# Performance work log

Measured on AMD Instinct MI355X. Metric: run time of the kernel, lower is better.

The kernel has to match this reference:

```python
import math, functools
import jax, jax.numpy as jnp
from jax import lax
import numpy as np

D_MODEL = 1024
BATCH = 8
SEQ = 8192
DEPTH = 2

GRID_W = 64
CTX_LEN = 256
N_EVEN = (DEPTH + 1) // 2
N_ODD = DEPTH // 2
N_MOD = 6
NORM_EPS = 1e-6

RWKV_HEADS = 8
RWKV_HEAD_DIM = 64
RWKV_WIDTH = RWKV_HEADS * RWKV_HEAD_DIM
DECAY_LORA = 64
ICLR_LORA = 64
GATE_LORA = 128
RWKV_GN_EPS = 64e-5
RWKV_SPLITS = (RWKV_WIDTH, RWKV_WIDTH, RWKV_WIDTH, DECAY_LORA, DECAY_LORA, ICLR_LORA, ICLR_LORA, GATE_LORA)
RWKV_COLS = sum(RWKV_SPLITS)

SSD_HEADS = 8
SSD_HEAD_DIM = 64
SSD_WIDTH = SSD_HEADS * SSD_HEAD_DIM
SSD_GROUPS = 2
SSD_STATE = 128
SSD_CONV = 3
SSD_CHUNK = 128
SSD_XBC = SSD_WIDTH + 2 * SSD_GROUPS * SSD_STATE
SSD_SPLITS = (SSD_WIDTH, SSD_XBC, SSD_HEADS, SSD_HEADS)
SSD_COLS = sum(SSD_SPLITS)

EVEN_IN = RWKV_COLS + SSD_COLS
MIX_WIDTH = RWKV_WIDTH + SSD_WIDTH

RET_HEADS = 8
RET_QK_DIM = 128
RET_V_DIM = 256
RET_CHUNK = 128
RET_V = RET_HEADS * RET_V_DIM
RET_SPLITS = (RET_HEADS * RET_QK_DIM, RET_HEADS * RET_QK_DIM, RET_V, RET_V)
RET_IN = sum(RET_SPLITS)
ROPE_BASE = 10000.0

D_FF = 2816
FFN_CONV = 3


def split_last(x, sizes):
    return jnp.split(x, np.cumsum(sizes)[:-1].tolist(), axis=-1)


def to_heads(t, n_heads):
    return t.reshape(t.shape[:-1] + (n_heads, t.shape[-1] // n_heads))


def rms_norm(x, g=None, eps=NORM_EPS):
    xf = x.astype(jnp.float32)
    y = xf * lax.rsqrt(jnp.mean(xf * xf, axis=-1, keepdims=True) + eps)
    if g is not None:
        y = y * g.astype(jnp.float32)
    return y.astype(x.dtype)


def modulate(h, shift, scale):
    return h * (1 + scale) + shift


def depthwise_conv_seq(x, w, b):
    k = w.shape[0]
    y = lax.conv_general_dilated(x, w[:, None, :], (1,), [(k // 2, k // 2)],
                                 dimension_numbers=('NWC', 'WIO', 'NWC'), feature_group_count=x.shape[-1])
    return y + b


def depthwise_conv_grid(x, w, b):
    bsz, t, ch = x.shape
    rows = t // GRID_W
    k = w.shape[0]
    y = lax.conv_general_dilated(x.reshape(bsz, rows, GRID_W, ch), w[:, :, None, :], (1, 1),
                                 [(k // 2, k // 2), (k // 2, k // 2)],
                                 dimension_numbers=('NHWC', 'HWIO', 'NHWC'), feature_group_count=ch)
    return y.reshape(bsz, t, ch) + b


def token_shift_bidir(u, mu_prev, mu_next):
    prev = jnp.pad(u, ((0, 0), (1, 0), (0, 0)))[:, :-1]
    nxt = jnp.pad(u, ((0, 0), (0, 1), (0, 0)))[:, 1:]
    return u + mu_prev * (prev - u) + mu_next * (nxt - u)


def rope_2d(x):
    t, dk = x.shape[1], x.shape[-1]
    n = dk // 4
    pos = jnp.arange(t)
    row = (pos // GRID_W).astype(jnp.float32)
    col = (pos % GRID_W).astype(jnp.float32)
    inv = ROPE_BASE ** (-jnp.arange(n, dtype=jnp.float32) / n)
    ang = jnp.concatenate([row[:, None] * inv, col[:, None] * inv], axis=-1)[:, None, :]
    cos, sin = jnp.cos(ang).astype(x.dtype), jnp.sin(ang).astype(x.dtype)
    x1, x2 = jnp.split(x, 2, axis=-1)
    return jnp.concatenate([x1 * cos - x2 * sin, x2 * cos + x1 * sin], axis=-1)


def run_bidirectional(scan_f, scan_b, ctx_f, ctx_b, lat_f, lat_b, state0):
    flip = lambda ts: tuple(jnp.flip(t, 1) for t in ts)
    yc_f, sc_f = scan_f(*ctx_f, state0)
    yl_f, _ = scan_f(*lat_f, sc_f)
    yc_b, sc_b = scan_b(*flip(ctx_b), state0)
    yl_b, _ = scan_b(*flip(lat_b), sc_b)
    return yc_f + jnp.flip(yc_b, 1), yl_f + jnp.flip(yl_b, 1)


def rwkv7_scan(r, decay, k, v, a, b, s0):
    def step(s, inp):
        r_t, w_t, k_t, v_t, a_t, b_t = inp
        sa = jnp.einsum('bhvk,bhk->bhv', s, a_t)
        s = s * w_t[:, :, None, :] + sa[..., None] * b_t[:, :, None, :] + v_t[..., None] * k_t[:, :, None, :]
        return s, jnp.einsum('bhvk,bhk->bhv', s, r_t)
    xs = tuple(jnp.moveaxis(t.astype(jnp.float32), 1, 0) for t in (r, decay, k, v, a, b))
    s, ys = lax.scan(step, s0.astype(jnp.float32), xs)
    return jnp.moveaxis(ys, 0, 1), s


def ssd_scan(x, dt, bm, cm, h0, A):
    f32 = jnp.float32
    bsz, t, nh, hp = x.shape
    ng, ns = bm.shape[2], bm.shape[3]
    hg = nh // ng
    L = SSD_CHUNK
    nc = t // L
    x = x.astype(f32).reshape(bsz, nc, L, ng, hg, hp)
    dt = dt.astype(f32).reshape(bsz, nc, L, ng, hg)
    bm = bm.astype(f32).reshape(bsz, nc, L, ng, ns)
    cm = cm.astype(f32).reshape(bsz, nc, L, ng, ns)
    cs = jnp.cumsum(dt * A.astype(f32).reshape(ng, hg), axis=2)
    xdt = x * dt[..., None]
    causal = jnp.tril(jnp.ones((L, L), bool))[:, :, None, None]
    seg = cs[:, :, :, None] - cs[:, :, None, :]
    decay = jnp.exp(jnp.where(causal, seg, -jnp.inf))
    cb = jnp.einsum('bclgn,bcsgn->bclsg', cm, bm)
    y = jnp.einsum('bclsg,bclsgh,bcsghp->bclghp', cb, decay, xdt)
    states = jnp.einsum('bcsgn,bcsgh,bcsghp->bcghpn', bm, jnp.exp(cs[:, :, -1:] - cs), xdt)
    def step(h, inp):
        s_c, a_c = inp
        return a_c[..., None, None] * h + s_c, h
    h_t, h_prev = lax.scan(step, h0.astype(f32).reshape(bsz, ng, hg, hp, ns),
                           (jnp.moveaxis(states, 1, 0), jnp.moveaxis(jnp.exp(cs[:, :, -1]), 1, 0)))
    h_prev = jnp.moveaxis(h_prev, 0, 1)
    y = y + jnp.einsum('bclgn,bcghpn,bclgh->bclghp', cm, h_prev, jnp.exp(cs))
    return y.reshape(bsz, t, nh, hp), h_t.reshape(bsz, nh, hp, ns)


def retention_scan(q, k, v, s0, log_gamma):
    f32 = jnp.float32
    bsz, t, nh, dk = q.shape
    dv = v.shape[-1]
    L = RET_CHUNK
    nc = t // L
    q = q.astype(f32).reshape(bsz, nc, L, nh, dk)
    k = k.astype(f32).reshape(bsz, nc, L, nh, dk)
    v = v.astype(f32).reshape(bsz, nc, L, nh, dv)
    lg = log_gamma.astype(f32)
    pos = jnp.arange(L, dtype=f32)
    rel = pos[:, None] - pos[None, :]
    inner = jnp.where(rel[..., None] >= 0, jnp.exp(jnp.maximum(rel, 0.0)[..., None] * lg), 0.0)
    scores = jnp.einsum('bclhd,bcshd->bclsh', q, k) * inner
    y = jnp.einsum('bclsh,bcshe->bclhe', scores, v)
    k_end = k * jnp.exp((L - 1 - pos)[:, None] * lg)[:, :, None]
    states = jnp.einsum('bcshd,bcshe->bchde', k_end, v)
    chunk_decay = jnp.exp(L * lg)[:, None, None]
    def step(s, s_c):
        return chunk_decay * s + s_c, s
    s_t, s_prev = lax.scan(step, s0.astype(f32), jnp.moveaxis(states, 1, 0))
    s_prev = jnp.moveaxis(s_prev, 0, 1)
    q_dec = q * jnp.exp((pos + 1)[:, None] * lg)[:, :, None]
    y = y + jnp.einsum('bclhd,bchde->bclhe', q_dec, s_prev)
    return y.reshape(bsz, t, nh, dv), s_t


def even_features(h, p):
    f32 = jnp.float32
    proj = h @ p['w_in']
    rw = token_shift_bidir(proj[..., :RWKV_COLS], p['mu_prev'], p['mu_next'])
    r, k, v, wd_f, wd_b, ad_f, ad_b, gd = split_last(rw, RWKV_SPLITS)
    rh, vh, kh = to_heads(r, RWKV_HEADS), to_heads(v, RWKV_HEADS), to_heads(k, RWKV_HEADS)
    kk = to_heads(k * p['k_k'], RWKV_HEADS).astype(f32)
    kk = kk / jnp.maximum(jnp.sqrt(jnp.sum(kk * kk, axis=-1, keepdims=True)), 1e-12)
    def direction(wd, ad, w0, w2, a0, a2):
        logw = (-jax.nn.softplus(-(w0 + jnp.tanh(wd) @ w2)) - 0.5).astype(f32)
        iclr = jax.nn.sigmoid(a0 + ad @ a2)
        k_dir = to_heads(k * (1 + (iclr - 1) * p['k_a']), RWKV_HEADS)
        iclr = to_heads(iclr, RWKV_HEADS)
        return (rh, to_heads(jnp.exp(-jnp.exp(logw)), RWKV_HEADS), k_dir, vh, -kk, kk * iclr)
    rw_f = direction(wd_f, ad_f, p['w0_f'], p['w2_f'], p['a0_f'], p['a2_f'])
    rw_b = direction(wd_b, ad_b, p['w0_b'], p['w2_b'], p['a0_b'], p['a2_b'])
    bonus = jnp.sum(rh * kh * p['r_k'], axis=-1, keepdims=True) * vh
    gate = jax.nn.sigmoid(gd) @ p['g2']
    z, xbc, dtr_f, dtr_b = split_last(proj[..., RWKV_COLS:], SSD_SPLITS)
    xbc = jax.nn.silu(depthwise_conv_seq(xbc, p['conv_w'], p['conv_b']))
    xs, bm, cm = split_last(xbc, (SSD_WIDTH, SSD_GROUPS * SSD_STATE, SSD_GROUPS * SSD_STATE))
    xs = to_heads(xs, SSD_HEADS)
    bm = to_heads(bm, SSD_GROUPS)
    cm = to_heads(cm, SSD_GROUPS)
    dt_f = jax.nn.softplus(dtr_f + p['dt_bias_f'])
    dt_b = jax.nn.softplus(dtr_b + p['dt_bias_b'])
    return {'rwkv_f': rw_f, 'rwkv_b': rw_b, 'bonus': bonus, 'gate': gate, 'z': z, 'xs': xs,
            'ssd_f': (xs, dt_f, bm, cm), 'ssd_b': (xs, dt_b, bm, cm)}


def even_mixer(hc, hx, p, need_ctx):
    f32 = jnp.float32
    fc, fx = even_features(hc, p), even_features(hx, p)
    bsz = hx.shape[0]
    s0 = jnp.zeros((bsz, RWKV_HEADS, RWKV_HEAD_DIM, RWKV_HEAD_DIM), f32)
    rk_c, rk_x = run_bidirectional(rwkv7_scan, rwkv7_scan, fc['rwkv_f'], fc['rwkv_b'],
                                   fx['rwkv_f'], fx['rwkv_b'], s0)
    h0 = jnp.zeros((bsz, SSD_HEADS, SSD_HEAD_DIM, SSD_STATE), f32)
    scan_f = functools.partial(ssd_scan, A=-jnp.exp(p['A_log_f'].astype(f32)))
    scan_b = functools.partial(ssd_scan, A=-jnp.exp(p['A_log_b'].astype(f32)))
    sd_c, sd_x = run_bidirectional(scan_f, scan_b, fc['ssd_f'], fc['ssd_b'], fx['ssd_f'], fx['ssd_b'], h0)

    def finish(f, y_rk, y_sd, dtype):
        mean = jnp.mean(y_rk, axis=-1, keepdims=True)
        var = jnp.var(y_rk, axis=-1, keepdims=True)
        y_rk = (y_rk - mean) * lax.rsqrt(var + RWKV_GN_EPS)
        y_rk = y_rk * p['ln_w'].reshape(RWKV_HEADS, RWKV_HEAD_DIM) + p['ln_b'].reshape(RWKV_HEADS, RWKV_HEAD_DIM)
        y_rk = (y_rk + f['bonus']).reshape(y_rk.shape[:-2] + (RWKV_WIDTH,)) * f['gate']
        y_sd = y_sd + p['D'][:, None] * f['xs']
        y_sd = rms_norm(y_sd.reshape(y_sd.shape[:-2] + (SSD_WIDTH,)) * jax.nn.silu(f['z']), p['norm_w'])
        return jnp.concatenate([y_rk, y_sd], axis=-1).astype(dtype) @ p['w_out']

    yx = finish(fx, rk_x, sd_x, hx.dtype)
# ... rest of the reference not shown
```

## Files before the change

kernel.hip:

```cpp
#include <hip/hip_runtime.h>
#include <hip/hip_cooperative_groups.h>
#include <cstdio>
namespace cg = cooperative_groups;

typedef unsigned short u16;
using bf16x8 = __attribute__((ext_vector_type(8))) short;
using f32x4 = __attribute__((ext_vector_type(4))) float;
using u32x4 = __attribute__((ext_vector_type(4))) unsigned int;

#define NTOK 67584
#define NCTX 2048
#define NLAT 65536
#define PW 3472
#define LDS_BYTES 147456
#define HALF_LDS 73728
#define LTID ((int)(TT & 255))
#define VBID ((int)(blockIdx.x * 2 + (TT >> 8)))
__device__ __forceinline__ int opaque_tid() { int t = threadIdx.x; asm volatile("" : "+v"(t)); return t; }
#define VGRID ((int)(gridDim.x * 2))

enum { I_X = 0, I_C, I_CTX, I_CCTX, I_MODW, I_MODB, I_N1G, I_N2G, I_FUP, I_FCW, I_FCB, I_FDN,
       I_EVIN, I_MUP, I_MUN, I_W0F, I_W0B, I_W2F, I_W2B, I_A0F, I_A0B, I_A2F, I_A2B, I_G2, I_KK, I_KA, I_RK,
       I_LNW, I_LNB, I_SCW, I_SCB, I_DTBF, I_DTBB, I_ALF, I_ALB, I_SD, I_SNW, I_EVOUT, I_RIN, I_L2F, I_L2B, I_ROUT, I_FNG, N_IN };

// ... 732 lines not shown
#pragma unroll
    for (int u = 0; u < 4; ++u) { sv[u] = *sptr(u); tv[u] = totof(u); }
#pragma unroll 1
    for (int j0 = 0; j0 < 64; j0 += 4) {
      f32x4 sn[4]; float tn[4];
#pragma unroll
      for (int u = 0; u < 4; ++u) {
        const int jn = j0 + 4 + u;
        const int jc = jn < 66 ? jn : 65;
        sn[u] = *sptr(jc); tn[u] = totof(jc);
      }
#pragma unroll
      for (int u = 0; u < 4; ++u) {
        *sptr(j0 + u) = hh;
        hh = hh * __expf(tv[u]) + sv[u];
      }
#pragma unroll
      for (int u = 0; u < 4; ++u) { sv[u] = sn[u]; tv[u] = tn[u]; }
    }
#pragma unroll
    for (int u = 0; u < 2; ++u) {
      *sptr(64 + u) = hh;
      hh = hh * __expf(tv[u]) + sv[u];
    }
  }
}

__device__ __forceinline__ void phase_ssd_out(const Params& p, char* smem) {
  const int TT = opaque_tid();
  u16* P = (u16*)(p.ws + O_P);
  const float* dtb = (const float*)(p.ws + O_DT); const float* csb = (const float*)(p.ws + O_CS);
  const float* states = (const float*)(p.ws + O_STATES);
  const float* cw = p.in[I_SCW]; const float* cb = p.in[I_SCB];
  const u16* X = (const u16*)((const char*)p.out + DO_HX);
  u16* Cs = (u16*)smem;
  u16* Bs = Cs + 64 * 136;
  u16* Gs = Bs; u16* Hs = Bs + 64 * 136;
  u16* XT = Bs + 128 * 136;
  float* csf = (float*)(XT + 64 * 136);
  float* csbk = csf + 128; float* dtf = csbk + 128; float* dtbk = dtf + 128;
  const int tid = LTID, lane = tid & 63, wave = tid >> 6;
  for (int vb = VBID; vb < 528 * 16; vb += VGRID) {
    const int lh = vb & 1, h = (vb >> 1) & 7, cidx = vb >> 4, g = h >> 2;
    const int mb = cidx * 128;
    f32x4 hv[2][8];
#pragma unroll
    for (int d = 0; d < 2; ++d) {
      const float* hp = states + (((size_t)d * 528 + cidx) * 8 + h) * 8192;
#pragma unroll
      for (int i = 0; i < 8; ++i) { int item = tid + i * 256; hv[d][i] = *(const f32x4*)(hp + (item >> 5) * 128 + (item & 31) * 4); }
    }
    __syncthreads();
    if (tid < 128) {
      size_t o0 = ((size_t)0 * NTOK + mb + tid) * 8 + h, o1 = ((size_t)1 * NTOK + mb + tid) * 8 + h;
      csf[tid] = csb[o0]; csbk[tid] = csb[o1]; dtf[tid] = dtb[o0]; dtbk[tid] = dtb[o1];
    }
#pragma unroll
    for (int i = 0; i < 4; ++i) {
      int item = tid + i * 256; int cg = item & 15, l = item >> 4;
      *(u32x4*)(Cs + l * 136 + cg * 8) = *(const u32x4*)(X + (size_t)(mb + lh * 64 + l) * 1024 + 768 + g * 128 + cg * 8);
    }
#pragma unroll
    for (int i = 0; i < 8; ++i) {
      int item = tid + i * 256; int cg = item & 15, sidx = item >> 4;
      *(u32x4*)(Bs + sidx * 136 + cg * 8) = *(const u32x4*)(X + (size_t)(mb + sidx) * 1024 + 512 + g * 128 + cg * 8);
    }
#pragma unroll
    for (int i = 0; i < 2; ++i) {
      int item = tid + i * 256; int lp = item & 63, cg = item >> 6;
      int l0 = 2 * lp;
      const u16* xp = X + (size_t)(mb + l0) * 1024 + h * 64 + cg * 8;
      u32x4 x0 = *(const u32x4*)xp, x1 = *(const u32x4*)(xp + 1024);
#pragma unroll
      for (int e = 0; e < 4; ++e) {
        *(unsigned*)(XT + (cg * 8 + 2 * e) * 136 + l0) = (x0[e] & 0xffffu) | (x1[e] << 16);
        *(unsigned*)(XT + (cg * 8 + 2 * e + 1) * 136 + l0) = (x0[e] >> 16) | (x1[e] & 0xffff0000u);
      }
    }
    __syncthreads();
    f32x4 cbacc[8];
#pragma unroll
    for (int t = 0; t < 8; ++t) cbacc[t] = (f32x4){0, 0, 0, 0};
#pragma unroll 1
    for (int kk = 0; kk < 128; kk += 32) {
      bf16x8 af = ldfrag(Cs, 136, wave * 16, kk, lane);
#pragma unroll
      for (int t = 0; t < 8; ++t) cbacc[t] = mma(af, ldfrag(Bs, 136, t * 16, kk, lane), cbacc[t]);
    }
    __syncthreads();
    const int lloc = wave * 16 + (lane & 15);
    const int l = lh * 64 + lloc;
    const float cfl = csf[l], cbl = csbk[l];
#pragma unroll 2
    for (int t = 0; t < 8; ++t) {
      float gv[4];
#pragma unroll
      for (int j = 0; j < 4; ++j) {
        int s = t * 16 + (lane >> 4) * 4 + j;
        float f = 0.f;
        if (s <= l) f += __expf(cfl - csf[s]) * dtf[s];
        if (s >= l) f += __expf(cbl - csbk[s]) * dtbk[s];
        gv[j] = cbacc[t][j] * f;
      }
      *(uint2*)(Gs + lloc * 136 + t * 16 + (lane >> 4) * 4) = pack4(gv[0], gv[1], gv[2], gv[3]);
    }
    __syncthreads();
    f32x4 yacc[4];
#pragma unroll
    for (int t = 0; t < 4; ++t) yacc[t] = (f32x4){0, 0, 0, 0};
#pragma unroll 1
    for (int kk = 0; kk < 128; kk += 32) {
      bf16x8 af = ldfrag(Gs, 136, wave * 16, kk, lane);
#pragma unroll
      for (int t = 0; t < 4; ++t) yacc[t] = mma(af, ldfrag(XT, 136, t * 16, kk, lane), yacc[t]);
    }
#pragma unroll
    for (int d = 0; d < 2; ++d) {
      __syncthreads();
#pragma unroll
      for (int i = 0; i < 8; ++i) {
        int item = tid + i * 256;
        int pp = item >> 5, n4 = (item & 31) * 4;
        *(uint2*)(Hs + pp * 136 + n4) = pack4(hv[d][i][0], hv[d][i][1], hv[d][i][2], hv[d][i][3]);
      }
      __syncthreads();
      f32x4 ia[4];
#pragma unroll
      for (int t = 0; t < 4; ++t) ia[t] = (f32x4){0, 0, 0, 0};
#pragma unroll 1
      for (int kk = 0; kk < 128; kk += 32) {
        bf16x8 af = ldfrag(Cs, 136, wave * 16, kk, lane);
#pragma unroll
        for (int t = 0; t < 4; ++t) ia[t] = mma(af, ldfrag(Hs, 136, t * 16, kk, lane), ia[t]);
      }
      float sc = __expf(d ? cbl : cfl);
#pragma unroll
      for (int t = 0; t < 4; ++t)
#pragma unroll
        for (int j = 0; j < 4; ++j) yacc[t][j] += sc * ia[t][j];
    }
    const float Dh = p.in[I_SD][h];
    const int m = mb + l;
#pragma unroll
    for (int t = 0; t < 4; ++t) {
      int p0 = t * 16 + (lane >> 4) * 4;
      float o[4];
#pragma unroll
      for (int j = 0; j < 4; ++j) o[j] = yacc[t][j] + Dh * bf2f(XT[(p0 + j) * 136 + l]);
      *(uint2*)(P + (size_t)m * PW + 1024 + h * 64 + p0) = pack4(o[0], o[1], o[2], o[3]);
    }
  }
}

__device__ __forceinline__ void phase_finish(const Params& p) {
  const int TT = opaque_tid();
  const u16* __restrict__ P = (const u16*)(p.ws + O_P);
  const u16* __restrict__ Sv = (const u16*)(p.ws + O_SV);
  const u16* __restrict__ G = (const u16*)((const char*)p.out + DO_G);
  const float* __restrict__ bonus = (const float*)(p.ws + O_BONUS);
  u16* __restrict__ mixed = (u16*)(p.ws + O_MIXED);
  const int lane = LTID & 63, wv = LTID >> 6;
  const int h = lane >> 3, c = h * 64 + (lane & 7) * 8;
  float lnw[8], lnb[8], nw[8];
  load8f(p.in[I_LNW] + c, lnw); load8f(p.in[I_LNB] + c, lnb); load8f(p.in[I_SNW] + c, nw);
#pragma unroll 2
  for (int m = VBID * 4 + wv; m < NTOK; m += VGRID * 4) {
    const u16* row = P + (size_t)m * PW;
    float yf[8], yb[8], sv[8], gg[8], ys[8], z[8];
    unpack8(*(const u32x4*)(row + c), yf);
    unpack8(*(const u32x4*)(row + 512 + c), yb);
    unpack8(*(const u32x4*)(Sv + (size_t)m * 512 + c), sv);
    unpack8(*(const u32x4*)(G + (size_t)m * 512 + c), gg);
    unpack8(*(const u32x4*)(row + 1024 + c), ys);
    unpack8(*(const u32x4*)(row + 1920 + c), z);
    const float bn = bonus[m * 8 + h];
    float sum = 0.f;
#pragma unroll
    for (int i = 0; i < 8; ++i) { yf[i] += yb[i]; sum += yf[i]; }
    const float mean = red8(sum) * (1.f / 64.f);
    float vs = 0.f;
#pragma unroll
    for (int i = 0; i < 8; ++i) { yf[i] -= mean; vs += yf[i] * yf[i]; }
    const float rs = rsqrtf(red8(vs) * (1.f / 64.f) + 64e-5f);
    float o1[8], t[8]; float ss = 0.f;
#pragma unroll
    for (int i = 0; i < 8; ++i) {
      o1[i] = (yf[i] * rs * lnw[i] + lnb[i] + bn * sv[i]) * gg[i];
      t[i] = ys[i] * siluf_(z[i]);
      ss += t[i] * t[i];
    }
    ss = wave_sum(ss);
    const float rstd = rsqrtf(ss * (1.f / 512.f) + 1e-6f);
#pragma unroll
    for (int i = 0; i < 8; ++i) t[i] = t[i] * rstd * nw[i];
    *(u32x4*)(mixed + (size_t)m * 1024 + c) = pack8(o1);
    *(u32x4*)(mixed + (size_t)m * 1024 + 512 + c) = pack8(t);
  }
}

__device__ __forceinline__ void phase_ffnconv(const Params& p, int layer, int r0) {
  const int TT = opaque_tid();
  u16* GV = (u16*)(p.ws + O_GV);
  const float* cw = p.in[I_FCW] + (size_t)layer * 9 * 2816;
  const float* cb = p.in[I_FCB] + (size_t)layer * 2816;
  const int gt = VBID * 256 + LTID;
  const int ngrp = (VGRID * 256) / 352;
  if (gt >= ngrp * 352) return;
  const int j = (gt % 352) * 8, tl = gt / 352;
  float w[9][8], bias[8];
#pragma unroll
  for (int k = 0; k < 9; ++k) load8f(cw + k * 2816 + j, w[k]);
  load8f(cb + j, bias);
  const u32x4 z4 = {0u, 0u, 0u, 0u};
#pragma unroll 1
  for (int m0 = r0 + tl; m0 < NTOK; m0 += 2 * ngrp) {
    u32x4 g[2][9]; u32x4 vq[2];
#pragma unroll
    for (int q = 0; q < 2; ++q) {
      const int m = (m0 + q * ngrp < NTOK) ? m0 + q * ngrp : m0;
      const bool isctx = m < NCTX;
      const int t = isctx ? (m & 255) : ((m - NCTX) & 8191);
      const int rr = t >> 6, cc = t & 63;
#pragma unroll
      for (int dy = -1; dy <= 1; ++dy)
#pragma unroll
        for (int dx = -1; dx <= 1; ++dx) {
          const int k = (dy + 1) * 3 + dx + 1;
          const bool valid = isctx ? (dy == 0 && t + dx >= 0 && t + dx < 256)
                                   : (rr + dy >= 0 && rr + dy < 128 && cc + dx >= 0 && cc + dx < 64);
          const int mm = valid ? m + dy * 64 + dx : m;
          u32x4 qv = *(const u32x4*)(GV + (size_t)mm * 5632 + j);
          g[q][k] = valid ? qv : z4;
        }
      vq[q] = *(const u32x4*)(GV + (size_t)m * 5632 + 2816 + j);
    }
    asm volatile("" ::: "memory");
#pragma unroll
    for (int q = 0; q < 2; ++q) {
      const int m = m0 + q * ngrp;
      if (m < NTOK) {
        float acc[8];
#pragma unroll
        for (int i = 0; i < 8; ++i) acc[i] = bias[i];
#pragma unroll
        for (int k = 0; k < 9; ++k)
#pragma unroll
          for (int e = 0; e < 4; ++e) {
            acc[2 * e] += w[k][2 * e] * XLO(g[q][k][e]);
            acc[2 * e + 1] += w[k][2 * e + 1] * XHI(g[q][k][e]);
          }
        float o[8];
#pragma unroll
        for (int e = 0; e < 4; ++e) {
          o[2 * e] = geluf_(acc[2 * e]) * XLO(vq[q][e]);
          o[2 * e + 1] = geluf_(acc[2 * e + 1]) * XHI(vq[q][e]);
        }
        *(u32x4*)(GV + (size_t)m * 5632 + 2816 + j) = pack8(o);
      }
    }
  }
}

__device__ __forceinline__ void phase_rope(const Params& p) {
  const int TT = opaque_tid();
  u16* QKV = (u16*)(p.ws + O_QKV);
  const float* rope = (const float*)(p.ws + O_ROPE);
  const int total = NLAT * 128;
  const int nthr = VGRID * 256;
  for (int idx0 = VBID * 256 + LTID; idx0 < total; idx0 += nthr * 4) {
    u32x4 a[4], bq[4];
#pragma unroll
    for (int u = 0; u < 4; ++u) {
      const int idx = idx0 + u * nthr;
      if (idx >= total) continue;
      const int t = idx >> 7, r = idx & 127;
      const int jg = r & 7, hh = (r >> 3) & 7, qk = r >> 6;
      const u16* base = QKV + (size_t)(NCTX + t) * 4096 + qk * 1024 + hh * 128 + jg * 8;
      a[u] = *(const u32x4*)base; bq[u] = *(const u32x4*)(base + 64);
    }
    asm volatile("" ::: "memory");
#pragma unroll
    for (int u = 0; u < 4; ++u) {
      const int idx = idx0 + u * nthr;
      if (idx >= total) continue;
      const int t = idx >> 7, r = idx & 127;
      const int jg = r & 7, hh = (r >> 3) & 7, qk = r >> 6;
      const int pos = t & 8191, prow = pos >> 6, pcol = pos & 63;
      const int j = jg * 8;
      u16* base = QKV + (size_t)(NCTX + t) * 4096 + qk * 1024 + hh * 128 + j;
      float x1[8], x2[8], o1[8], o2[8];
      unpack8(a[u], x1); unpack8(bq[u], x2);
      const float* ct = j < 32 ? rope + prow * 32 + j : rope + 8192 + pcol * 32 + j - 32;
      const float* stb = j < 32 ? rope + 4096 + prow * 32 + j : rope + 8192 + 2048 + pcol * 32 + j - 32;
      float cs[8], sn[8];
      load8f(ct, cs); load8f(stb, sn);
#pragma unroll
      for (int i = 0; i < 8; ++i) { o1[i] = x1[i] * cs[i] - x2[i] * sn[i]; o2[i] = x2[i] * cs[i] + x1[i] * sn[i]; }
      *(u32x4*)base = pack8(o1);
      *(u32x4*)(base + 64) = pack8(o2);
    }
  }
}

__device__ __forceinline__ void phase_retention(const Params& p, char* smem) {
  const u16* QKV = (const u16*)(p.ws + O_QKV);
  u16* Y = (u16*)(p.ws + O_Y);
  u16* Qs = (u16*)smem;
  u16* Ks = Qs + 64 * 136;
  u16* KT = Ks + 64 * 136;
  u16* VT = KT + 128 * 72;
  u16* Sb = VT + 64 * 72;
  u16* Pm = Sb + 64 * 136;
  const int tid = opaque_tid(), lane = tid & 63, wave = tid >> 6;
  const int quad = lane >> 4, l16 = lane & 15;
  const int rt = wave & 3, chf = wave >> 2;
  for (int vb = blockIdx.x; vb < 256; vb += gridDim.x) {
    const int xq_ = vb >> 3, bh_ = (vb & 7) * 8 + (xq_ >> 2);
    const int b = bh_ >> 3, h = bh_ & 7, sl = xq_ & 3;
#pragma unroll 1
    for (int d = 0; d < 2; ++d) {
      const float l2 = d ? p.in[I_L2B][h] : p.in[I_L2F][h];
      const float lg = log1pf(-exp2f(-l2));
      const float gC = __expf(lg * 64.f);
      f32x4 st[4];
#pragma unroll
      for (int t = 0; t < 4; ++t) st[t] = (f32x4){0, 0, 0, 0};
      u32x4 rq[2], rk[2], rv;
      auto chunk_m0 = [&](int cs_) { return d ? scan_tok(1, b, cs_ * 64 + 63) : scan_tok(0, b, cs_ * 64); };
      auto gload = [&](int cs_) {
        int m0 = chunk_m0(cs_);
#pragma unroll
        for (int i = 0; i < 2; ++i) {
          int item = tid + i * 512; int row = item & 63, c8 = (item >> 6) * 8;
          const u16* bp = QKV + (size_t)(m0 + row) * 4096 + h * 128 + c8;
          rq[i] = *(const u32x4*)bp;
          rk[i] = *(const u32x4*)(bp + 1024);
        }
        {
          int row = tid & 63, c8 = (tid >> 6) * 8;
          rv = *(const u32x4*)(QKV + (size_t)(m0 + row) * 4096 + 2048 + h * 256 + sl * 64 + c8);
        }
      };
      auto sstore = [&]() {
#pragma unroll
        for (int i = 0; i < 2; ++i) {
          int item = tid + i * 512; int row = item & 63, c8 = (item >> 6) * 8;
          *(u32x4*)(Qs + row * 136 + c8) = rq[i];
          *(u32x4*)(Ks + row * 136 + c8) = rk[i];
          float ke = __expf(lg * (float)(d ? row : 63 - row));
#pragma unroll
          for (int e = 0; e < 4; ++e) {
            KT[(c8 + 2 * e) * 72 + row] = f2bf(bf2f((u16)(rk[i][e] & 0xffff)) * ke);
            KT[(c8 + 2 * e + 1) * 72 + row] = f2bf(bf2f((u16)(rk[i][e] >> 16)) * ke);
          }
        }
        {
          int row = tid & 63, c8 = (tid >> 6) * 8;
#pragma unroll
          for (int e = 0; e < 4; ++e) {
            VT[(c8 + 2 * e) * 72 + row] = (u16)(rv[e] & 0xffff);
            VT[(c8 + 2 * e + 1) * 72 + row] = (u16)(rv[e] >> 16);
          }
        }
#pragma unroll
        for (int t = 0; t < 4; ++t)
          *(uint2*)(Sb + (rt * 16 + l16) * 136 + (4 * chf + t) * 16 + quad * 4) = pack4(st[t][0], st[t][1], st[t][2], st[t][3]);
      };
      gload(0);
#pragma unroll 1
      for (int cs_ = 0; cs_ < 132; ++cs_) {
        const int m0 = chunk_m0(cs_);
        __syncthreads();
        sstore();
        __syncthreads();
        if (cs_ + 1 < 132) gload(cs_ + 1);
        u16* const ypb = Y + (size_t)(m0 + rt * 16 + l16 - NCTX) * 2048 + h * 256 + sl * 64 + quad * 4;
        uint2 yprev[2] = {make_uint2(0u, 0u), make_uint2(0u, 0u)};
        if (d && m0 >= NCTX) {
#pragma unroll
          for (int t = 0; t < 2; ++t) yprev[t] = *(const uint2*)(ypb + (2 * chf + t) * 16);
        }
        f32x4 sc[2];
#pragma unroll
        for (int t = 0; t < 2; ++t) sc[t] = (f32x4){0, 0, 0, 0};
#pragma unroll
        for (int kk = 0; kk < 128; kk += 32) {
          bf16x8 af = ldfrag(Qs, 136, rt * 16, kk, lane);
#pragma unroll
          for (int t = 0; t < 2; ++t) sc[t] = mma(af, ldfrag(Ks, 136, (2 * chf + t) * 16, kk, lane), sc[t]);
        }
        const int l = rt * 16 + l16;
#pragma unroll
        for (int t = 0; t < 2; ++t) {
          float pv[4];
#pragma unroll
          for (int j = 0; j < 4; ++j) {
            int s = (2 * chf + t) * 16 + quad * 4 + j;
            int dist = d ? s - l : l - s;
            pv[j] = dist >= 0 ? sc[t][j] * __expf(lg * (float)dist) : 0.f;
          }
          *(uint2*)(Pm + l * 72 + (2 * chf + t) * 16 + quad * 4) = pack4(pv[0], pv[1], pv[2], pv[3]);
        }
        __syncthreads();
        f32x4 ya[2], yi[2];
#pragma unroll
        for (int t = 0; t < 2; ++t) { ya[t] = (f32x4){0, 0, 0, 0}; yi[t] = (f32x4){0, 0, 0, 0}; }
#pragma unroll
        for (int kk = 0; kk < 64; kk += 32) {
          bf16x8 af = ldfrag(Pm, 72, rt * 16, kk, lane);
#pragma unroll
          for (int t = 0; t < 2; ++t) ya[t] = mma(af, ldfrag(VT, 72, (2 * chf + t) * 16, kk, lane), ya[t]);
        }
#pragma unroll
        for (int kk = 0; kk < 128; kk += 32) {
          bf16x8 af = ldfrag(Qs, 136, rt * 16, kk, lane);
#pragma unroll
          for (int t = 0; t < 2; ++t) yi[t] = mma(af, ldfrag(Sb, 136, (2 * chf + t) * 16, kk, lane), yi[t]);
        }
#pragma unroll
        for (int t = 0; t < 4; ++t) { st[t][0] *= gC; st[t][1] *= gC; st[t][2] *= gC; st[t][3] *= gC; }
#pragma unroll
        for (int kk = 0; kk < 64; kk += 32) {
          bf16x8 af = ldfrag(VT, 72, rt * 16, kk, lane);
#pragma unroll
          for (int t = 0; t < 4; ++t) st[t] = mma(af, ldfrag(KT, 72, (4 * chf + t) * 16, kk, lane), st[t]);
        }
        if (m0 >= NCTX) {
          const float qd = __expf(lg * (float)(d ? 64 - l : l + 1));
          u16* yp = Y + (size_t)(m0 + l - NCTX) * 2048 + h * 256 + sl * 64 + quad * 4;
#pragma unroll
          for (int t = 0; t < 2; ++t) {
            float o[4];
#pragma unroll
            for (int j = 0; j < 4; ++j) o[j] = ya[t][j] + qd * yi[t][j];
            u16* yq = yp + (2 * chf + t) * 16;
            if (d) {
              const uint2 prev = yprev[t];
              o[0] += bf2f((u16)(prev.x & 0xffff)); o[1] += bf2f((u16)(prev.x >> 16));
              o[2] += bf2f((u16)(prev.y & 0xffff)); o[3] += bf2f((u16)(prev.y >> 16));
            }
            *(uint2*)yq = pack4(o[0], o[1], o[2], o[3]);
          }
        }
      }
    }
  }
}

__device__ __forceinline__ void phase_ynorm(const Params& p) {
  const int TT = opaque_tid();
  const u16* __restrict__ Y = (const u16*)(p.ws + O_Y);
  float* __restrict__ rstd = (float*)(p.ws + O_RSTD);
  const int lane = LTID & 63, wv = LTID >> 6;
#pragma unroll 2
  for (int m = VBID * 4 + wv; m < NLAT; m += VGRID * 4) {
#pragma unroll
    for (int h = 0; h < 8; ++h) {
      uint2 q = *(const uint2*)(Y + (size_t)m * 2048 + h * 256 + lane * 4);
      float a = bf2f((u16)(q.x & 0xffff)), b2 = bf2f((u16)(q.x >> 16)), c = bf2f((u16)(q.y & 0xffff)), d = bf2f((u16)(q.y >> 16));
      float ss = wave_sum(a * a + b2 * b2 + c * c + d * d);
      if (lane == 0) rstd[m * 8 + h] = rsqrtf(ss * (1.f / 256.f) + 1e-6f);
    }
  }
}

__device__ __forceinline__ void phase_final(const Params& p) {
  const int TT = opaque_tid();
  const float* g = p.in[I_FNG];
  const int lane = LTID & 63, wv = LTID >> 6;
  for (int m = (VBID * 4 + wv) * 2; m < NLAT; m += VGRID * 8) {
    float4 v[2][4]; float ss[2] = {0.f, 0.f};
#pragma unroll
    for (int q = 0; q < 2; ++q)
#pragma unroll
      for (int i = 0; i < 4; ++i) v[q][i] = *(const float4*)(p.out + (size_t)(m + q) * 1024 + i * 256 + lane * 4);
#pragma unroll
    for (int q = 0; q < 2; ++q) {
#pragma unroll
      for (int i = 0; i < 4; ++i) ss[q] += v[q][i].x * v[q][i].x + v[q][i].y * v[q][i].y + v[q][i].z * v[q][i].z + v[q][i].w * v[q][i].w;
      ss[q] = wave_sum(ss[q]);
    }
#pragma unroll
    for (int q = 0; q < 2; ++q) {
      const float rstd = rsqrtf(ss[q] * (1.f / 1024.f) + 1e-6f);
#pragma unroll
      for (int i = 0; i < 4; ++i) {
        int c = i * 256 + lane * 4;
        float4 gg = *(const float4*)(g + c);
        *(float4*)(p.out + (size_t)(m + q) * 1024 + c) = make_float4(v[q][i].x * rstd * gg.x, v[q][i].y * rstd * gg.y, v[q][i].z * rstd * gg.z, v[q][i].w * rstd * gg.w);
      }
    }
  }
}

#define XB_TMO      128
#define XB_XCNT(j)  (256  + 64 * (j))
#define XB_XSUB(j)  (1280 + 64 * (j))
#define XB_XGEN(j)  (2304 + 64 * (j))
#define XB_TOP      3328
#define XB_TOPGEN   3392
#define XCD_BAR_WORDS 3456
#define XB_SPIN_CAP (1u << 22)
#define LAS __attribute__((address_space(3)))
__device__ __forceinline__ unsigned xb_ld(unsigned* p)              { return __hip_atomic_load(p, __ATOMIC_RELAXED, __HIP_MEMORY_SCOPE_AGENT); }
__device__ __forceinline__ unsigned xb_add(unsigned* p, unsigned v) { return __hip_atomic_fetch_add(p, v, __ATOMIC_RELAXED, __HIP_MEMORY_SCOPE_AGENT); }
__device__ __forceinline__ unsigned xb_xcc_id() { return (unsigned)__builtin_amdgcn_s_getreg((3 << 11) | 20) & 0xFu; }
#define XB_SPIN(cond, bar) do { unsigned _sp = 0; while (cond) { __builtin_amdgcn_s_sleep(1); \
    if ((++_sp & 255u) == 0u) { if (xb_ld(&(bar)[XB_TMO])) break; if (_sp > XB_SPIN_CAP) { atomicAdd(&(bar)[XB_TMO], 1u); break; } } } } while (0)
struct XcdBarrier { unsigned* bar; unsigned x; volatile LAS unsigned* st; };
__device__ __forceinline__ XcdBarrier xcd_barrier_post(unsigned* bar, volatile LAS unsigned* st) {
  XcdBarrier b; b.bar = bar; b.x = xb_xcc_id(); b.st = st;
  if (threadIdx.x == 0) (void)xb_add(&bar[XB_XCNT(b.x)], 1u);
  return b;
}
__device__ __forceinline__ void xcd_barrier_complete(unsigned* bar, unsigned x, unsigned& nloc, unsigned& nx) {
  const unsigned G = gridDim.x * gridDim.y * gridDim.z;
  unsigned sum, cnt, mine, sp = 0u;
  for (;;) {
    sum = 0u; cnt = 0u; mine = 0u;
#pragma unroll
    for (unsigned j = 0; j < 16; ++j) { const unsigned c = xb_ld(&bar[XB_XCNT(j)]); sum += c; cnt += (c > 0u) ? 1u : 0u; mine = (j == x) ? c : mine; }
    if (sum == G) break;
    __builtin_amdgcn_s_sleep(1);
    if ((++sp & 255u) == 0u) { if (xb_ld(&bar[XB_TMO])) break; if (sp > XB_SPIN_CAP) { atomicAdd(&bar[XB_TMO], 1u); break; } }
  }
  nloc = mine > 0u ? mine : 1u; nx = cnt > 0u ? cnt : 1u;
}
__device__ __forceinline__ void xcd_barrier(const XcdBarrier& b) {
  asm volatile("s_waitcnt vmcnt(0)" ::: "memory");
  __syncthreads();
  if (threadIdx.x == 0) {
    unsigned* bar = b.bar;
    __builtin_amdgcn_s_waitcnt(0);
    unsigned nloc = b.st[0], nx = b.st[1];
    if (nloc == 0u) { xcd_barrier_complete(bar, b.x, nloc, nx); b.st[0] = nloc; b.st[1] = nx; }
    const unsigned old = xb_add(&bar[XB_XSUB(b.x)], 1u);
    const unsigned gen = old / nloc;
    if (old + 1u == (gen + 1u) * nloc) {
      __builtin_amdgcn_fence(__ATOMIC_RELEASE, "agent");
      asm volatile("s_waitcnt vmcnt(0)" ::: "memory");
      const unsigned og = xb_add(&bar[XB_TOP], 1u);
      const unsigned tg = og / nx;
      if (og + 1u == (tg + 1u) * nx) xb_add(&bar[XB_TOPGEN], 1u);
      else XB_SPIN(xb_ld(&bar[XB_TOPGEN]) == tg, bar);
      __builtin_amdgcn_fence(__ATOMIC_ACQUIRE, "agent");
      xb_add(&bar[XB_XGEN(b.x)], 1u);
      asm volatile("s_waitcnt vmcnt(0)" ::: "memory");
    } else {
      XB_SPIN(xb_ld(&bar[XB_XGEN(b.x)]) == gen, bar);
      __builtin_amdgcn_fence(__ATOMIC_ACQUIRE, "agent");
      asm volatile("s_waitcnt vmcnt(0)" ::: "memory");
    }
  }
  __syncthreads();
}

#ifndef PHMASK
#define PHMASK 0xFFFFFFFFFFFFFFFFull
#endif
#ifndef PHREP
#define PHREP 0ull
#endif
namespace pg8 {
#define PG8_LAS __attribute__((address_space(3)))
constexpr int BM = 256, BK = 64, HALF = 128, HTB = HALF * BK * 2, STAGE_BYTES = 8 * HTB, NXCD = 8, WGM = 4;
__device__ __forceinline__ int lds_byte(int r, int c) { const int st = (r >> 4) * 2 + (c >> 5), rr = r & 15, cc = c & 31, ob = rr * 64 + cc * 2; return st * 1024 + (ob ^ (((ob >> 9) & 1) << 5)); }
__device__ __forceinline__ void stage_rc(int b, int& R, int& C) { const int st = b / 1024, sb = b % 1024, swz = sb ^ (((sb >> 9) & 1) << 5); R = (st >> 1) * 16 + swz / 64; C = (st & 1) * 32 + (swz % 64) / 2; }
__device__ __forceinline__ int perm32(int rho) { const int n = rho >> 4, i = rho & 15; return 8 * (i >> 2) + 4 * n + (i & 3); }
struct Unit { int pm, pn; };
struct Gemm { const u16* A; const u16* Bt; int M, N, K, lda; };
struct StaticOrder {
  int nM, nN, nwg, G, c;
  __device__ void init(int M, int N, int G_, int c_) { nM = M / BM; nN = N / BM; nwg = nM * nN; G = G_; c = c_; }
  __device__ bool next(int i, Unit& u) const {
    const long L = (long)i * G + c; if (L >= nwg) return false;
    int wgid = (int)L; { const int q = nwg / NXCD, r = nwg % NXCD, xcd = wgid % NXCD, off = wgid / NXCD; wgid = (xcd < r ? xcd * (q + 1) : r * (q + 1) + (xcd - r) * q) + off; }
    const int nig = WGM * nN, gid = wgid / nig, fm = gid * WGM, gsz = (nM - fm) < WGM ? (nM - fm) : WGM;
    u.pm = fm + ((wgid % nig) % gsz); u.pn = (wgid % nig) / gsz; return true;
  }
};
template <class Epi>
__device__ __forceinline__ void gemm_phase(PG8_LAS unsigned char* lds, const Gemm g, const StaticOrder& S, const Epi& E) {
  const int tid = opaque_tid(), wid = __builtin_amdgcn_readfirstlane(tid >> 6), lane = tid & 63, wr = wid >> 2, wc = wid & 3, fr = lane & 15, fq = lane >> 4;
  const int K = g.K, nt = K / BK;
  unsigned voffA[2], voffB[2];
#pragma unroll
  for (int i = 0; i < 2; ++i) { int R, C; stage_rc(tid * 16 + i * 8192, R, C);
    const int Rb = Epi::PERM ? ((R & ~31) + perm32(R & 31)) : R;
    voffA[i] = (unsigned)(R * g.lda + C) * 2u; voffB[i] = (unsigned)(Rb * K + C) * 2u; }
  const size_t kstep = (size_t)(BK * 2);
  const size_t hstepA = (size_t)HALF * g.lda * 2, hstepB = (size_t)HALF * K * 2;
  const size_t tstepA = 2 * hstepA, tstepB = 2 * hstepB;
  const unsigned ldsw = (unsigned)wid * 1024u;
  const int aoff = lds_byte(wr * 64 + fr, fq * 8), boff = lds_byte(wc * 32 + fr, fq * 8);
#define PG8_SA(b, h) (((b) * 2 + (h)) * HTB)
#define PG8_SB(b, h) ((4 + (b) * 2 + (h)) * HTB)
#define PG8_STAGE(bufoff, gbase, voff) do { _Pragma("unroll") for (int _i = 0; _i < 2; ++_i) \
        __builtin_amdgcn_global_load_lds((const unsigned*)((const char*)(gbase) + (voff)[_i]), (PG8_LAS unsigned*)(lds + (bufoff) + ldsw + _i * 8192), 16, 0, 0); } while (0)
#define PG8_LDA(dst, b, h) do { _Pragma("unroll") for (int m = 0; m < 4; ++m) _Pragma("unroll") for (int k = 0; k < 2; ++k) dst[m][k] = *(const PG8_LAS bf16x8*)(lds + PG8_SA(b, h) + aoff + m * 2048 + k * 1024); } while (0)
#define PG8_LDB(dst, b, h) do { _Pragma("unroll") for (int n = 0; n < 2; ++n) _Pragma("unroll") for (int k = 0; k < 2; ++k) dst[n][k] = *(const PG8_LAS bf16x8*)(lds + PG8_SB(b, h) + boff + n * 2048 + k * 1024); } while (0)
#define PG8_MMA(ai, bj, At, Bt) do { __builtin_amdgcn_s_setprio(1); _Pragma("unroll") for (int m = 0; m < 4; ++m) _Pragma("unroll") for (int n = 0; n < 2; ++n) _Pragma("unroll") for (int k = 0; k < 2; ++k) \
        acc[ai][bj][m][n] = __builtin_amdgcn_mfma_f32_16x16x32_bf16(Bt[n][k], At[m][k], acc[ai][bj][m][n], 0, 0, 0); __builtin_amdgcn_s_setprio(0); } while (0)
#define PG8_WAIT_V(n) asm volatile("s_waitcnt vmcnt(" #n ")" ::: "memory")
#define PG8_WAIT_L(n) asm volatile("s_waitcnt lgkmcnt(" #n ")" ::: "memory")
#define PG8_BAR __builtin_amdgcn_s_barrier()
#define PG8_SCHED __builtin_amdgcn_sched_barrier(0)
  Unit cur, nxt; int ui = 0;
  if (!S.next(0, cur)) return;
  f32x4 acc[2][2][4][2];
#pragma unroll
  for (int a = 0; a < 2; ++a)
#pragma unroll
    for (int b = 0; b < 2; ++b)
#pragma unroll
      for (int m = 0; m < 4; ++m)
#pragma unroll
        for (int n = 0; n < 2; ++n) acc[a][b][m][n] = (f32x4){0.f, 0.f, 0.f, 0.f};
  bf16x8 At[4][2], B0[2][2], B1[2][2];
  const char* cA = (const char*)g.A + (size_t)cur.pm * tstepA; const char* cB = (const char*)g.Bt + (size_t)cur.pn * tstepB;
  PG8_STAGE(PG8_SB(0, 0), cB, voffB); PG8_STAGE(PG8_SA(0, 0), cA, voffA); PG8_STAGE(PG8_SB(0, 1), cB + hstepB, voffB); PG8_STAGE(PG8_SA(0, 1), cA + hstepA, voffA);
  if (wr == 1) PG8_BAR;
  PG8_WAIT_V(4); PG8_BAR;
  PG8_STAGE(PG8_SB(1, 0), cB + kstep, voffB); PG8_STAGE(PG8_SA(1, 0), cA + kstep, voffA); PG8_STAGE(PG8_SB(1, 1), cB + hstepB + kstep, voffB);
  PG8_WAIT_V(6); PG8_BAR;
  for (;;) {
    const bool has_next = S.next(ui + 1, nxt);
    const char* nA = has_next ? (const char*)g.A + (size_t)nxt.pm * tstepA : cA; const char* nB = has_next ? (const char*)g.Bt + (size_t)nxt.pn * tstepB : cB;
    for (int t = 0; t < nt; t += 2) {
      const bool last = (t == nt - 2);
      const char* a1 = cA + (size_t)(t + 1) * kstep;
      const char* a2 = last ? nA : cA + (size_t)(t + 2) * kstep; const char* b2 = last ? nB : cB + (size_t)(t + 2) * kstep;
      const char* a3 = a2 + kstep; const char* b3 = b2 + kstep;
      PG8_LDB(B0, 0, 0); PG8_SCHED; PG8_LDA(At, 0, 0); PG8_STAGE(PG8_SA(1, 1), a1 + hstepA, voffA);
      PG8_WAIT_L(8); PG8_BAR; PG8_WAIT_L(0); PG8_MMA(0, 0, At, B0); PG8_BAR; PG8_SCHED;
      PG8_LDB(B1, 0, 1); PG8_STAGE(PG8_SB(0, 0), b2, voffB);
      PG8_BAR; PG8_WAIT_L(0); PG8_MMA(0, 1, At, B1); PG8_BAR;
      PG8_LDA(At, 0, 1); PG8_STAGE(PG8_SA(0, 0), a2, voffA);
      PG8_BAR; PG8_WAIT_L(0); PG8_MMA(1, 0, At, B0); PG8_BAR; PG8_SCHED;
      PG8_STAGE(PG8_SB(0, 1), b2 + hstepB, voffB);
      PG8_WAIT_V(6); PG8_BAR; PG8_MMA(1, 1, At, B1); PG8_BAR;
      PG8_LDB(B0, 1, 0); PG8_SCHED; PG8_LDA(At, 1, 0); PG8_STAGE(PG8_SA(0, 1), a2 + hstepA, voffA);
      PG8_WAIT_L(8); PG8_BAR; PG8_WAIT_L(0); PG8_MMA(0, 0, At, B0); PG8_BAR; PG8_SCHED;
      PG8_LDB(B1, 1, 1); PG8_STAGE(PG8_SB(1, 0), b3, voffB);
      PG8_BAR; PG8_WAIT_L(0); PG8_MMA(0, 1, At, B1); PG8_BAR;
      PG8_LDA(At, 1, 1); PG8_STAGE(PG8_SA(1, 0), a3, voffA);
      PG8_BAR; PG8_WAIT_L(0); PG8_MMA(1, 0, At, B0); PG8_BAR; PG8_SCHED;
      PG8_STAGE(PG8_SB(1, 1), b3 + hstepB, voffB);
      PG8_WAIT_V(6); PG8_BAR; PG8_MMA(1, 1, At, B1); PG8_BAR;
    }
    E(acc, cur, wr, wc, fr, fq);
    if (!has_next) break;
#pragma unroll
    for (int a = 0; a < 2; ++a)
#pragma unroll
      for (int b = 0; b < 2; ++b)
#pragma unroll
        for (int m = 0; m < 4; ++m)
#pragma unroll
          for (int n = 0; n < 2; ++n) acc[a][b][m][n] = (f32x4){0.f, 0.f, 0.f, 0.f};
    cur = nxt; cA = nA; cB = nB; ++ui;
  }
  PG8_WAIT_V(0);
  if (wr == 0) PG8_BAR;
  PG8_BAR;
#undef PG8_SA
#undef PG8_SB
#undef PG8_STAGE
#undef PG8_LDA
#undef PG8_LDB
#undef PG8_MMA
#undef PG8_WAIT_V
#undef PG8_WAIT_L
#undef PG8_BAR
#undef PG8_SCHED
}
}

template <class Epi> struct PgEpi {
  static constexpr bool PERM = Epi::PERM;
  Epi e; int nreal;
  __device__ __forceinline__ void operator()(const f32x4 (&acc)[2][2][4][2], const pg8::Unit& u, int wr, int wc, int fr, int fq) const {
#pragma unroll
    for (int ai = 0; ai < 2; ++ai)
#pragma unroll
      for (int m = 0; m < 4; ++m) {
        const int row = u.pm * 256 + ai * 128 + wr * 64 + m * 16 + fr;
#pragma unroll
        for (int bj = 0; bj < 2; ++bj) {
          if constexpr (Epi::PERM) {
            const int col = u.pn * 256 + bj * 128 + wc * 32 + 8 * fq;
            if (col < nreal) e.store8(row, col, acc[ai][bj][m][0], acc[ai][bj][m][1]);
          } else {
#pragma unroll
            for (int n = 0; n < 2; ++n) {
              const int col = u.pn * 256 + bj * 128 + wc * 32 + n * 16 + 4 * fq;
              if (col < nreal) e(row, col, acc[ai][bj][m][n]);
            }
          }
        }
      }
  }
};
template <> struct PgEpi<EpiRes> {
  static constexpr bool PERM = false;
  EpiRes e; int nreal;
  __device__ __forceinline__ void operator()(const f32x4 (&acc)[2][2][4][2], const pg8::Unit& u, int wr, int wc, int fr, int fq) const {
    const int row0 = u.pm * 256 + e.moff;
    const int col0 = u.pn * 256 + wc * 32 + 4 * fq;
    const float* g = e.modv_l + (mod_row(row0) * 6 + e.gi) * 1024 + col0;
    f32x4 gv[2][2];
#pragma unroll
    for (int bj = 0; bj < 2; ++bj)
#pragma unroll
      for (int n = 0; n < 2; ++n) gv[bj][n] = *(const f32x4*)(g + bj * 128 + n * 16);
    const bool isctx = row0 < NCTX;
    const float* sb = isctx ? e.src_c + (size_t)row0 * 1024 : e.src_l + (size_t)(row0 - NCTX) * 1024;
    float* db = isctx ? e.dst_c + (size_t)row0 * 1024 : e.dst_l + (size_t)(row0 - NCTX) * 1024;
#pragma unroll
    for (int ai = 0; ai < 2; ++ai)
#pragma unroll
      for (int mp = 0; mp < 2; ++mp) {
        f32x4 x[2][2][2];
#pragma unroll
        for (int mi = 0; mi < 2; ++mi) {
          const size_t off = (size_t)(ai * 128 + wr * 64 + (mp * 2 + mi) * 16 + fr) * 1024 + col0;
#pragma unroll
          for (int bj = 0; bj < 2; ++bj)
#pragma unroll
            for (int n = 0; n < 2; ++n) x[mi][bj][n] = *(const f32x4*)(sb + off + bj * 128 + n * 16);
        }
        asm volatile("" ::: "memory");
#pragma unroll
        for (int mi = 0; mi < 2; ++mi) {
          const size_t off = (size_t)(ai * 128 + wr * 64 + (mp * 2 + mi) * 16 + fr) * 1024 + col0;
#pragma unroll
          for (int bj = 0; bj < 2; ++bj)
#pragma unroll
            for (int n = 0; n < 2; ++n) *(f32x4*)(db + off + bj * 128 + n * 16) = x[mi][bj][n] + gv[bj][n] * acc[ai][bj][mp * 2 + mi][n];
        }
        asm volatile("" ::: "memory");
      }
  }
};
template <> struct PgEpi<EpiGate> {
  static constexpr bool PERM = true;
  EpiGate e; int nreal;
// ... 216 lines not shown
```

Before: 9.366 ms.

## Use LDS transpose reads in retention, keep P in registers, double-buffer loads

The retention phase no longer writes transposed K and V copies element by element into shared memory. It stores V (and a decay-scaled V) row-major and reads transposed MMA fragments with ds_read_tr16_b64. Each wave now computes all four score tiles, so the P matrix stays in registers as the A operand. This drops the Pm round-trip and one block barrier per chunk. Global loads are prefetched two chunks ahead with two register sets, which raises register pressure and doubles the QK^T MMA work per wave.

Measured after the change: 9.334 ms. Within noise of the previous version (-0.3%).

```diff
diff --git a/kernel.hip b/kernel.hip
--- a/kernel.hip
+++ b/kernel.hip
@@ -1058,14 +1058,29 @@
   }
 }
 
+typedef short s16x4 __attribute__((ext_vector_type(4)));
+__device__ __forceinline__ bf16x8 ldfrag_tr(const u16* X, int stride, int row0, int k0, int lane) {
+  const int li = lane & 15, g = lane >> 4;
+  const u16* pp = X + (k0 + g * 8 + (li >> 2)) * stride + row0 + (li & 3) * 4;
+  const s16x4 lo = __builtin_amdgcn_ds_read_tr16_b64_v4i16((__attribute__((address_space(3))) s16x4*)pp);
+  const s16x4 hi = __builtin_amdgcn_ds_read_tr16_b64_v4i16((__attribute__((address_space(3))) s16x4*)(pp + 4 * stride));
+  return (bf16x8){lo[0], lo[1], lo[2], lo[3], hi[0], hi[1], hi[2], hi[3]};
+}
+__device__ __forceinline__ bf16x8 ldfrag_tr_acc(const u16* X, int stride, int row0, int k0, int lane) {
+  const int li = lane & 15, g = lane >> 4;
+  const u16* pp = X + (k0 + g * 4 + (li >> 2)) * stride + row0 + (li & 3) * 4;
+  const s16x4 lo = __builtin_amdgcn_ds_read_tr16_b64_v4i16((__attribute__((address_space(3))) s16x4*)pp);
+  const s16x4 hi = __builtin_amdgcn_ds_read_tr16_b64_v4i16((__attribute__((address_space(3))) s16x4*)(pp + 16 * stride));
+  return (bf16x8){lo[0], lo[1], lo[2], lo[3], hi[0], hi[1], hi[2], hi[3]};
+}
 __device__ __forceinline__ void phase_retention(const Params& p, char* smem) {
   const u16* QKV = (const u16*)(p.ws + O_QKV);
   u16* Y = (u16*)(p.ws + O_Y);
   u16* Qs = (u16*)smem;
   u16* Ks = Qs + 64 * 136;
-  u16* KT = Ks + 64 * 136;
-  u16* VT = KT + 128 * 72;
-  u16* Sb = VT + 64 * 72;
+  u16* Vs = Ks + 64 * 136;
+  u16* Vs2 = Vs + 64 * 72;
+  u16* Sb = Vs2 + 64 * 72;
   u16* Pm = Sb + 64 * 136;
   const int tid = opaque_tid(), lane = tid & 63, wave = tid >> 6;
   const int quad = lane >> 4, l16 = lane & 15;
@@ -1081,9 +1096,9 @@
       f32x4 st[4];
 #pragma unroll
       for (int t = 0; t < 4; ++t) st[t] = (f32x4){0, 0, 0, 0};
-      u32x4 rq[2], rk[2], rv;
+      u32x4 rqA[2], rkA[2], rvA, rqB[2], rkB[2], rvB;
       auto chunk_m0 = [&](int cs_) { return d ? scan_tok(1, b, cs_ * 64 + 63) : scan_tok(0, b, cs_ * 64); };
-      auto gload = [&](int cs_) {
+      auto gload = [&](int cs_, u32x4 (&rq)[2], u32x4 (&rk)[2], u32x4& rv) {
         int m0 = chunk_m0(cs_);
 #pragma unroll
         for (int i = 0; i < 2; ++i) {
@@ -1097,75 +1112,71 @@
           rv = *(const u32x4*)(QKV + (size_t)(m0 + row) * 4096 + 2048 + h * 256 + sl * 64 + c8);
         }
       };
-      auto sstore = [&]() {
+      auto sstore = [&](const u32x4 (&rq)[2], const u32x4 (&rk)[2], const u32x4& rv) {
 #pragma unroll
         for (int i = 0; i < 2; ++i) {
           int item = tid + i * 512; int row = item & 63, c8 = (item >> 6) * 8;
           *(u32x4*)(Qs + row * 136 + c8) = rq[i];
           *(u32x4*)(Ks + row * 136 + c8) = rk[i];
-          float ke = __expf(lg * (float)(d ? row : 63 - row));
-#pragma unroll
-          for (int e = 0; e < 4; ++e) {
-            KT[(c8 + 2 * e) * 72 + row] = f2bf(bf2f((u16)(rk[i][e] & 0xffff)) * ke);
-            KT[(c8 + 2 * e + 1) * 72 + row] = f2bf(bf2f((u16)(rk[i][e] >> 16)) * ke);
-          }
         }
         {
           int row = tid & 63, c8 = (tid >> 6) * 8;
-#pragma unroll
-          for (int e = 0; e < 4; ++e) {
-            VT[(c8 + 2 * e) * 72 + row] = (u16)(rv[e] & 0xffff);
-            VT[(c8 + 2 * e + 1) * 72 + row] = (u16)(rv[e] >> 16);
-          }
+          const float ke = __expf(lg * (float)(d ? row : 63 - row));
+          *(u32x4*)(Vs + row * 72 + c8) = rv;
+          u32x4 sv_;
+#pragma unroll
+          for (int e = 0; e < 4; ++e) sv_[e] = pack2(bf2f((u16)(rv[e] & 0xffff)) * ke, bf2f((u16)(rv[e] >> 16)) * ke);
+          *(u32x4*)(Vs2 + row * 72 + c8) = sv_;
         }
 #pragma unroll
         for (int t = 0; t < 4; ++t)
           *(uint2*)(Sb + (rt * 16 + l16) * 136 + (4 * chf + t) * 16 + quad * 4) = pack4(st[t][0], st[t][1], st[t][2], st[t][3]);
       };
-      gload(0);
-#pragma unroll 1
-      for (int cs_ = 0; cs_ < 132; ++cs_) {
+      gload(0, rqA, rkA, rvA);
+      gload(1, rqB, rkB, rvB);
+      auto body = [&](int cs_, u32x4 (&rq)[2], u32x4 (&rk)[2], u32x4& rv) {
         const int m0 = chunk_m0(cs_);
         __syncthreads();
-        sstore();
+        sstore(rq, rk, rv);
         __syncthreads();
-        if (cs_ + 1 < 132) gload(cs_ + 1);
         u16* const ypb = Y + (size_t)(m0 + rt * 16 + l16 - NCTX) * 2048 + h * 256 + sl * 64 + quad * 4;
         uint2 yprev[2] = {make_uint2(0u, 0u), make_uint2(0u, 0u)};
         if (d && m0 >= NCTX) {
 #pragma unroll
           for (int t = 0; t < 2; ++t) yprev[t] = *(const uint2*)(ypb + (2 * chf + t) * 16);
         }
-        f32x4 sc[2];
-#pragma unroll
-        for (int t = 0; t < 2; ++t) sc[t] = (f32x4){0, 0, 0, 0};
+        if (cs_ + 2 < 132) gload(cs_ + 2, rq, rk, rv);
+        f32x4 sc[4];
+#pragma unroll
+        for (int t = 0; t < 4; ++t) sc[t] = (f32x4){0, 0, 0, 0};
 #pragma unroll
         for (int kk = 0; kk < 128; kk += 32) {
           bf16x8 af = ldfrag(Qs, 136, rt * 16, kk, lane);
 #pragma unroll
-          for (int t = 0; t < 2; ++t) sc[t] = mma(af, ldfrag(Ks, 136, (2 * chf + t) * 16, kk, lane), sc[t]);
+          for (int t = 0; t < 4; ++t) sc[t] = mma(af, ldfrag(Ks, 136, t * 16, kk, lane), sc[t]);
         }
         const int l = rt * 16 + l16;
-#pragma unroll
-        for (int t = 0; t < 2; ++t) {
+        unsigned pk[4][2];
+#pragma unroll
+        for (int t = 0; t < 4; ++t) {
           float pv[4];
 #pragma unroll
           for (int j = 0; j < 4; ++j) {
-            int s = (2 * chf + t) * 16 + quad * 4 + j;
-            int dist = d ? s - l : l - s;
+            int s_ = t * 16 + quad * 4 + j;
+            int dist = d ? s_ - l : l - s_;
             pv[j] = dist >= 0 ? sc[t][j] * __expf(lg * (float)dist) : 0.f;
           }
-          *(uint2*)(Pm + l * 72 + (2 * chf + t) * 16 + quad * 4) = pack4(pv[0], pv[1], pv[2], pv[3]);
-        }
-        __syncthreads();
+          pk[t][0] = pack2(pv[0], pv[1]); pk[t][1] = pack2(pv[2], pv[3]);
+        }
         f32x4 ya[2], yi[2];
 #pragma unroll
         for (int t = 0; t < 2; ++t) { ya[t] = (f32x4){0, 0, 0, 0}; yi[t] = (f32x4){0, 0, 0, 0}; }
 #pragma unroll
-        for (int kk = 0; kk < 64; kk += 32) {
-          bf16x8 af = ldfrag(Pm, 72, rt * 16, kk, lane);
-#pragma unroll
-          for (int t = 0; t < 2; ++t) ya[t] = mma(af, ldfrag(VT, 72, (2 * chf + t) * 16, kk, lane), ya[t]);
+        for (int ks = 0; ks < 2; ++ks) {
+          const u32x4 pw = {pk[2 * ks][0], pk[2 * ks][1], pk[2 * ks + 1][0], pk[2 * ks + 1][1]};
+          bf16x8 af = __builtin_bit_cast(bf16x8, pw);
+#pragma unroll
+          for (int t = 0; t < 2; ++t) ya[t] = mma(af, ldfrag_tr_acc(Vs, 72, (2 * chf + t) * 16, ks * 32, lane), ya[t]);
         }
 #pragma unroll
         for (int kk = 0; kk < 128; kk += 32) {
@@ -1177,9 +1188,9 @@
         for (int t = 0; t < 4; ++t) { st[t][0] *= gC; st[t][1] *= gC; st[t][2] *= gC; st[t][3] *= gC; }
 #pragma unroll
         for (int kk = 0; kk < 64; kk += 32) {
-          bf16x8 af = ldfrag(VT, 72, rt * 16, kk, lane);
-#pragma unroll
-          for (int t = 0; t < 4; ++t) st[t] = mma(af, ldfrag(KT, 72, (4 * chf + t) * 16, kk, lane), st[t]);
+          bf16x8 af = ldfrag_tr(Vs2, 72, rt * 16, kk, lane);
+#pragma unroll
+          for (int t = 0; t < 4; ++t) st[t] = mma(af, ldfrag_tr(Ks, 136, (4 * chf + t) * 16, kk, lane), st[t]);
         }
         if (m0 >= NCTX) {
           const float qd = __expf(lg * (float)(d ? 64 - l : l + 1));
@@ -1198,6 +1209,11 @@
             *(uint2*)yq = pack4(o[0], o[1], o[2], o[3]);
           }
         }
+      };
+#pragma unroll 1
+      for (int cs_ = 0; cs_ < 132; cs_ += 2) {
+        body(cs_, rqA, rkA, rvA);
+        body(cs_ + 1, rqB, rkB, rvB);
       }
     }
   }
```
